# Kernel tuning notes

Hardware: AMD Instinct MI355X
Metric: run time of the kernel (lower is better)

The kernel has to match this reference:

```python
"""One layer of a hybrid autoregressive decoder trunk (parallel gated mixers, post-norm DeepNorm).

Inputs:
  x          (BATCH, SEQ, D_MODEL) float32  residual-stream input (embedding output)
  p          (DEPTH, BATCH, SEQ, 256) float32  per-layer input embeddings
  positions  (BATCH, SEQ) int32  token positions
  plus all learned parameters (per-layer ones stacked on a leading DEPTH axis).
Output:
  (BATCH, SEQ, D_MODEL) float32

Layer i (h = LayerNorm_emb(x) before the first layer):
  z = h @ W_in  -> columns split into [attn q | attn k | attn v | indexer q | indexer k |
                   indexer head weights | gMLP u | gMLP v | gate_attn | gate_gmlp]
  A = DSA sparse attention (lightning-indexer top-k, gathered keys, T5 relative bias)
  G = chunked causal gMLP spatial gating unit (8 groups x 128 ch, 128-position chunks)
  m = sigmoid(gate_attn) * (A @ W_A) + sigmoid(gate_gmlp) * (G @ W_G)
  h = LN1(alpha * h + m @ W_out)
  r = alpha * h + PEER(h)          (product-key retrieval over 128^2 single-neuron experts)
  h = LN2(r + sigmoid(r @ W_pg) * (p[i] @ W_pp))
"""
import math
import jax, jax.numpy as jnp
from jax import lax
import numpy as np

D_MODEL = 2048
BATCH = 1
SEQ = 8192
DEPTH = 1

N_ATTN_HEADS = 8
ATTN_HEAD_DIM = 128
ATTN_WIDTH = N_ATTN_HEADS * ATTN_HEAD_DIM
N_IDX_HEADS = 16
IDX_HEAD_DIM = 64
TOPK_MAX = 256
Q_BLOCK = 128

GMLP_CHUNK = 128
GMLP_GROUPS = 8
GMLP_GROUP_DIM = 128
GMLP_WIDTH = GMLP_GROUPS * GMLP_GROUP_DIM

N_REL_BUCKETS = 32
REL_MAX_DISTANCE = 128

PEER_HEADS = 8
PEER_N_KEYS = 128
PEER_N_EXPERTS = PEER_N_KEYS * PEER_N_KEYS
PEER_QUERY_DIM = 256
PEER_HALF = PEER_QUERY_DIM // 2
PEER_TOPK = 16
PEER_TOKEN_BLOCK = 128

PLE_DIM = 256

LN_EPS = 1e-5
DEEPNORM_ALPHA = (2.0 * DEPTH) ** 0.25
DEEPNORM_BETA = (8.0 * DEPTH) ** -0.25

IN_SPLITS = (ATTN_WIDTH, ATTN_WIDTH, ATTN_WIDTH, N_IDX_HEADS * IDX_HEAD_DIM, IDX_HEAD_DIM,
             N_IDX_HEADS, GMLP_WIDTH, GMLP_WIDTH, D_MODEL, D_MODEL)
IN_WIDTH = sum(IN_SPLITS)
IN_OFFSETS = tuple(int(o) for o in np.cumsum(IN_SPLITS)[:-1])


def layer_norm(x, g, b):
    xf = x.astype(jnp.float32)
    mu = jnp.mean(xf, axis=-1, keepdims=True)
    var = jnp.mean(jnp.square(xf - mu), axis=-1, keepdims=True)
    y = (xf - mu) * lax.rsqrt(var + LN_EPS)
    return (y * g.astype(jnp.float32) + b.astype(jnp.float32)).astype(x.dtype)


def rel_bucket(dist):
    n = jnp.maximum(dist, 0)
    max_exact = N_REL_BUCKETS // 2
    nf = jnp.maximum(n, 1).astype(jnp.float32)
    large = max_exact + (jnp.log(nf / max_exact) / math.log(REL_MAX_DISTANCE / max_exact)
                         * (N_REL_BUCKETS - max_exact)).astype(jnp.int32)
    large = jnp.minimum(large, N_REL_BUCKETS - 1)
    return jnp.where(n < max_exact, n, large)


def dsa_attention(q, k, v, q_idx, k_idx, w_idx, positions, rel_bias):
    B, S = positions.shape
    top_k = min(TOPK_MAX, S // 4)
    n_blk = S // Q_BLOCK
    f32 = jnp.float32

    def to_blocks(a):
        return jnp.moveaxis(a.reshape((B, n_blk, Q_BLOCK) + a.shape[2:]), 1, 0)

    k_idx_f = k_idx.astype(f32)
    gather = jax.vmap(lambda a, i: a[i])

    def block(args):
        qb, qib, wb, pb = args
        dots = jnp.einsum('bqhd,bsd->bqhs', qib.astype(f32), k_idx_f) * (IDX_HEAD_DIM ** -0.5)
        idx_score = jnp.einsum('bqh,bqhs->bqs', wb.astype(f32) * (N_IDX_HEADS ** -0.5),
                               jax.nn.relu(dots))
        causal = positions[:, None, :] <= pb[:, :, None]
        idx_score = jnp.where(causal, idx_score, -jnp.inf)
        _, sel = lax.top_k(idx_score, top_k)
        kg = gather(k, sel)
        vg = gather(v, sel)
        kpos = gather(positions, sel)
        dist = pb[:, :, None] - kpos
        bias = jnp.moveaxis(rel_bias[rel_bucket(dist)], -1, 2)
        logits = (jnp.einsum('bqhd,bqkhd->bqhk', qb, kg).astype(f32) * (ATTN_HEAD_DIM ** -0.5)
                  + bias.astype(f32))
        logits = jnp.where((dist >= 0)[:, :, None, :], logits, -jnp.inf)
        probs = jax.nn.softmax(logits, axis=-1).astype(v.dtype)
        return jnp.einsum('bqhk,bqkhd->bqhd', probs, vg)

    out = lax.map(block, (to_blocks(q), to_blocks(q_idx), to_blocks(w_idx), to_blocks(positions)))
    return jnp.moveaxis(out, 0, 1).reshape(B, S, ATTN_WIDTH)


def chunked_sgu(u, v, w_s, b_s, ln_g, ln_b):
    B, S, _ = u.shape
    u = jax.nn.gelu(u)
    v = layer_norm(jax.nn.gelu(v), ln_g, ln_b)
    n_chunk = S // GMLP_CHUNK
    vc = v.reshape(B, n_chunk, GMLP_CHUNK, GMLP_GROUPS, GMLP_GROUP_DIM)
    mask = jnp.tril(jnp.ones((GMLP_CHUNK, GMLP_CHUNK), dtype=bool))
    w = jnp.where(mask[None], w_s, jnp.zeros_like(w_s))
    mixed = jnp.einsum('gts,bnsgc->bntgc', w, vc) + b_s.T[None, None, :, :, None]
    return u * mixed.reshape(B, S, GMLP_WIDTH)


def peer_ffn(x, w_q, sub_keys, expert_u, expert_v):
    B, S, D = x.shape
    xt = x.reshape(B * S, D)
    q = (xt @ w_q).reshape(B * S, PEER_HEADS, 2, PEER_HALF).astype(jnp.float32)
    scores = jnp.einsum('nhpd,hpkd->nhpk', q, sub_keys.astype(jnp.float32))
    half_s, half_i = lax.top_k(scores, PEER_TOPK)
    cand = half_s[:, :, 0, :, None] + half_s[:, :, 1, None, :]
    cand = cand.reshape(B * S, PEER_HEADS, PEER_TOPK * PEER_TOPK)
    best_s, best_c = lax.top_k(cand, PEER_TOPK)
    i1 = jnp.take_along_axis(half_i[:, :, 0], best_c // PEER_TOPK, axis=-1)
    i2 = jnp.take_along_axis(half_i[:, :, 1], best_c % PEER_TOPK, axis=-1)
    experts = i1 * PEER_N_KEYS + i2
    gates = jax.nn.softmax(best_s, axis=-1).astype(x.dtype)
    n_blk = (B * S) // PEER_TOKEN_BLOCK

    def block(args):
        xb, eb, gb = args
        act = jax.nn.gelu(jnp.einsum('td,thkd->thk', xb, expert_u[eb]))
        return jnp.einsum('thk,thkd->td', gb * act, expert_v[eb])

    out = lax.map(block, (xt.reshape(n_blk, PEER_TOKEN_BLOCK, D),
                          experts.reshape(n_blk, PEER_TOKEN_BLOCK, PEER_HEADS, PEER_TOPK),
                          gates.reshape(n_blk, PEER_TOKEN_BLOCK, PEER_HEADS, PEER_TOPK)))
    return out.reshape(B, S, D)


def setup_inputs(seed: int = 0) -> dict:
    key = jax.random.key(seed)
    ks = jax.random.split(key, 32)
    f32 = jnp.float32
    nrm = lambda k, shape, s: jax.random.normal(k, shape, f32) * s
    L, D = DEPTH, D_MODEL
    return {
        'x': nrm(ks[0], (BATCH, SEQ, D), 1.0),
        'p': nrm(ks[1], (DEPTH, BATCH, SEQ, PLE_DIM), 1.0),
        'positions': jnp.broadcast_to(jnp.arange(SEQ, dtype=jnp.int32), (BATCH, SEQ)),
        'ln_emb_g': 1.0 + nrm(ks[2], (D,), 0.01),
        'ln_emb_b': nrm(ks[3], (D,), 0.01),
        'rel_bias': nrm(ks[4], (N_REL_BUCKETS, N_ATTN_HEADS), 0.5),
        'w_in': nrm(ks[5], (L, D, IN_WIDTH), D ** -0.5),
        'gmlp_ln_g': 1.0 + nrm(ks[6], (L, GMLP_WIDTH), 0.01),
        'gmlp_ln_b': nrm(ks[7], (L, GMLP_WIDTH), 0.01),
        'gmlp_w_s': nrm(ks[8], (L, GMLP_GROUPS, GMLP_CHUNK, GMLP_CHUNK), 0.5 * GMLP_CHUNK ** -0.5),
        'gmlp_b_s': 1.0 + nrm(ks[9], (L, GMLP_GROUPS, GMLP_CHUNK), 0.01),
        'w_br_attn': nrm(ks[10], (L, ATTN_WIDTH, D), DEEPNORM_BETA * ATTN_WIDTH ** -0.5),
        'w_br_gmlp': nrm(ks[11], (L, GMLP_WIDTH, D), DEEPNORM_BETA * GMLP_WIDTH ** -0.5),
        'w_mix_out': nrm(ks[12], (L, D, D), DEEPNORM_BETA * D ** -0.5),
        'ln1_g': 1.0 + nrm(ks[13], (L, D), 0.01),
        'ln1_b': nrm(ks[14], (L, D), 0.01),
        'peer_w_q': nrm(ks[15], (L, D, PEER_HEADS * PEER_QUERY_DIM), D ** -0.5),
        'peer_sub_keys': nrm(ks[16], (L, PEER_HEADS, 2, PEER_N_KEYS, PEER_HALF), PEER_HALF ** -0.5),
        'peer_u': nrm(ks[17], (L, PEER_N_EXPERTS, D), D ** -0.5),
        'peer_v': nrm(ks[18], (L, PEER_N_EXPERTS, D), DEEPNORM_BETA * PEER_HEADS ** -0.5),
        'ple_w_proj': nrm(ks[19], (L, PLE_DIM, D), DEEPNORM_BETA * PLE_DIM ** -0.5),
        'ple_w_gate': nrm(ks[20], (L, D, D), D ** -0.5),
        'ln2_g': 1.0 + nrm(ks[21], (L, D), 0.01),
        'ln2_b': nrm(ks[22], (L, D), 0.01),
    }


def reference(x, p, positions, ln_emb_g, ln_emb_b, rel_bias, w_in, gmlp_ln_g, gmlp_ln_b,
              gmlp_w_s, gmlp_b_s, w_br_attn, w_br_gmlp, w_mix_out, ln1_g, ln1_b, peer_w_q,
              peer_sub_keys, peer_u, peer_v, ple_w_proj, ple_w_gate, ln2_g, ln2_b):
    B, S, _ = x.shape
    h = layer_norm(x, ln_emb_g, ln_emb_b)
    for i in range(DEPTH):
        z = h @ w_in[i]
        q, k, v, qi, ki, wi, gu, gv, ga, gg = jnp.split(z, IN_OFFSETS, axis=-1)
        attn = dsa_attention(q.reshape(B, S, N_ATTN_HEADS, ATTN_HEAD_DIM),
                             k.reshape(B, S, N_ATTN_HEADS, ATTN_HEAD_DIM),
                             v.reshape(B, S, N_ATTN_HEADS, ATTN_HEAD_DIM),
                             qi.reshape(B, S, N_IDX_HEADS, IDX_HEAD_DIM),
                             ki, wi, positions, rel_bias)
        gm = chunked_sgu(gu, gv, gmlp_w_s[i], gmlp_b_s[i], gmlp_ln_g[i], gmlp_ln_b[i])
        merged = (jax.nn.sigmoid(ga) * (attn @ w_br_attn[i])
                  + jax.nn.sigmoid(gg) * (gm @ w_br_gmlp[i]))
        h = layer_norm(DEEPNORM_ALPHA * h + merged @ w_mix_out[i], ln1_g[i], ln1_b[i])
        r = DEEPNORM_ALPHA * h + peer_ffn(h, peer_w_q[i], peer_sub_keys[i], peer_u[i], peer_v[i])
        ple = jax.nn.sigmoid(r @ ple_w_gate[i]) * (p[i] @ ple_w_proj[i])
        h = layer_norm(r + ple, ln2_g[i], ln2_b[i])
    return h
```

## Files before the change

### kernel.hip

```cpp
#include <hip/hip_runtime.h>
#include <hip/hip_cooperative_groups.h>
#include <cstdio>
#include <cstdint>
namespace cg = cooperative_groups;
#ifndef MK_COOP
#define MK_COOP 1
#endif
#define DBG_NO_ATTN 0
#define DBG_ATTN_X2 0
#define DBG_PEER_X2 0
#define DBG_NO_PEER 0
#define DBG_NO_GMLP 0
#define DBG_GMLP_X2 0
#define DBG_PLE_S 1.0f
#define DBG_MIX_S 1.0f
#define DBG_ATTN_HI_S 1.0f
#define DBG_LOGIT_S 1.0f
#define DBG_NO_BIAS 0
#define DBG_REP_PHASE -1
#define DBG_REP_SUB 0
#define DBG_ALL_CG 0
#define DBG_PEER_NEXP 128
namespace pg8 {
#define PG8_LAS __attribute__((address_space(3)))
// ... 456 lines not shown
    }
};
struct EpiMerge {
    static constexpr bool PERM = true, AFTER_DRAIN = false;
    const bf16* gate; const float* T; bf16* O; int ldc;
    __device__ __forceinline__ void operator()(const f32x4 (&acc)[2][2][4][2], const Unit& u, int wr, int wc, int fr, int fq) const {
        const int row0 = u.pm * BM + wr * 64 + fr, col0 = u.pn * BM + wc * 32 + 8 * fq;
#pragma unroll
        for (int ai = 0; ai < 2; ++ai)
#pragma unroll
            for (int m = 0; m < 4; ++m) { const size_t off = (size_t)(row0 + ai * HALF + m * 16) * ldc + col0;
#pragma unroll
                for (int bj = 0; bj < 2; ++bj) { const v4u g = *(const GAS v4u*)(gate + off + bj * HALF);
                    const f32x4 t0 = *(const GAS f32x4*)(T + off + bj * HALF), t1 = *(const GAS f32x4*)(T + off + bj * HALF + 4);
                    f32x4 v0 = acc[ai][bj][m][0], v1 = acc[ai][bj][m][1];
                    v0[0] = t0[0] + v0[0] * bflo(g.x); v0[1] = t0[1] + v0[1] * bfhi(g.x); v0[2] = t0[2] + v0[2] * bflo(g.y); v0[3] = t0[3] + v0[3] * bfhi(g.y);
                    v1[0] = t1[0] + v1[0] * bflo(g.z); v1[1] = t1[1] + v1[1] * bfhi(g.z); v1[2] = t1[2] + v1[2] * bflo(g.w); v1[3] = t1[3] + v1[3] * bfhi(g.w);
                    v4u w; w.x = pk2(v0[0], v0[1]); w.y = pk2(v0[2], v0[3]); w.z = pk2(v1[0], v1[1]); w.w = pk2(v1[2], v1[3]);
                    *(GAS v4u*)(O + off + bj * HALF) = w; } }
    }
};
struct EpiMix {
    static constexpr bool PERM = false, AFTER_DRAIN = false;
    const float* x; const float* stats; const float* g; const float* b; float* Y; int ldc;
    __device__ __forceinline__ void operator()(const f32x4 (&acc)[2][2][4][2], const Unit& u, int wr, int wc, int fr, int fq) const {
        const int row0 = u.pm * BM + wr * 64 + fr, col0 = u.pn * BM + wc * 32 + 4 * fq;
        f32x4 gv[2][2], bv[2][2];
#pragma unroll
        for (int bj = 0; bj < 2; ++bj)
#pragma unroll
            for (int n = 0; n < 2; ++n) { gv[bj][n] = *(const GAS f32x4*)(g + col0 + bj * HALF + n * 16); bv[bj][n] = *(const GAS f32x4*)(b + col0 + bj * HALF + n * 16); }
#pragma unroll
        for (int ai = 0; ai < 2; ++ai)
#pragma unroll
            for (int m = 0; m < 4; ++m) { const int r = row0 + ai * HALF + m * 16; const size_t off = (size_t)r * ldc + col0;
                const float mean = stats[2 * r], rstd = stats[2 * r + 1];
#pragma unroll
                for (int bj = 0; bj < 2; ++bj)
#pragma unroll
                    for (int n = 0; n < 2; ++n) { const f32x4 xv = *(const GAS f32x4*)(x + off + bj * HALF + n * 16);
                        const f32x4 h = (xv - mean) * rstd * gv[bj][n] + bv[bj][n];
                        *(GAS f32x4*)(Y + off + bj * HALF + n * 16) = h * ALPHA + acc[ai][bj][m][n] * DBG_MIX_S; } }
    }
};
struct EpiF32 {
    static constexpr bool PERM = false, AFTER_DRAIN = false;
    float* Y; int ldc;
    __device__ __forceinline__ void operator()(const f32x4 (&acc)[2][2][4][2], const Unit& u, int wr, int wc, int fr, int fq) const {
        const int row0 = u.pm * BM + wr * 64 + fr, col0 = u.pn * BM + wc * 32 + 4 * fq;
#pragma unroll
        for (int ai = 0; ai < 2; ++ai)
#pragma unroll
            for (int m = 0; m < 4; ++m) { const size_t off = (size_t)(row0 + ai * HALF + m * 16) * ldc + col0;
#pragma unroll
                for (int bj = 0; bj < 2; ++bj)
#pragma unroll
                    for (int n = 0; n < 2; ++n) *(GAS f32x4*)(Y + off + bj * HALF + n * 16) = acc[ai][bj][m][n]; }
    }
};
struct EpiPle {
    static constexpr bool PERM = false, AFTER_DRAIN = false;
    const float* R; const float* T2; float* Y; int ldc;
    __device__ __forceinline__ void operator()(const f32x4 (&acc)[2][2][4][2], const Unit& u, int wr, int wc, int fr, int fq) const {
        const int row0 = u.pm * BM + wr * 64 + fr, col0 = u.pn * BM + wc * 32 + 4 * fq;
#pragma unroll
        for (int ai = 0; ai < 2; ++ai)
#pragma unroll
            for (int m = 0; m < 4; ++m) { const size_t off = (size_t)(row0 + ai * HALF + m * 16) * ldc + col0;
#pragma unroll
                for (int bj = 0; bj < 2; ++bj)
#pragma unroll
                    for (int n = 0; n < 2; ++n) { const f32x4 rv = *(const GAS f32x4*)(R + off + bj * HALF + n * 16), tv = *(const GAS f32x4*)(T2 + off + bj * HALF + n * 16);
                        const f32x4 a = acc[ai][bj][m][n]; f32x4 o;
#pragma unroll
                        for (int e = 0; e < 4; ++e) o[e] = rv[e] + DBG_PLE_S * sigmoidf_(a[e]) * tv[e];
                        *(GAS f32x4*)(Y + off + bj * HALF + n * 16) = o; } }
    }
};
}

__device__ __forceinline__ f32x16 mfma32(bf16x8 a, bf16x8 b, f32x16 c) { return __builtin_amdgcn_mfma_f32_32x32x16_bf16(a, b, c, 0, 0, 0); }
__device__ __forceinline__ void unpack8(const v4u a, float (&x)[8]) { x[0] = bflo(a.x); x[1] = bfhi(a.x); x[2] = bflo(a.y); x[3] = bfhi(a.y); x[4] = bflo(a.z); x[5] = bfhi(a.z); x[6] = bflo(a.w); x[7] = bfhi(a.w); }

__device__ __forceinline__ void gmlp_unit(Frame& F, int unit) {
    const int n = unit >> 3, g = unit & 7, row0 = n * 128;
    const bf16* gvb = (const bf16*)(F.ws + WS_GV); const bf16* gub = (const bf16*)(F.ws + WS_GU); bf16* gm = (bf16*)(F.ws + WS_GM);
    LAS float* st = (LAS float*)F.lds;
    LAS bf16* VT = (LAS bf16*)(F.lds + 1024);
    for (int i = 0; i < 16; ++i) { const int r = F.wave * 16 + i;
        const GAS v4u* rp = (const GAS v4u*)(gvb + (size_t)(row0 + r) * GW);
        const v4u a = rp[F.lane], b = rp[64 + F.lane];
        float x[16]; { float t0[8], t1[8]; unpack8(a, t0); unpack8(b, t1);
#pragma unroll
            for (int e = 0; e < 8; ++e) { x[e] = t0[e]; x[8 + e] = t1[e]; } }
        float s = 0.f;
#pragma unroll
        for (int e = 0; e < 16; ++e) s += x[e];
        const float mean = wave_sum(s) * (1.f / GW); float s2 = 0.f;
#pragma unroll
        for (int e = 0; e < 16; ++e) { const float d = x[e] - mean; s2 += d * d; }
        const float rstd = 1.f / sqrtf(wave_sum(s2) * (1.f / GW) + LN_EPS);
        if (F.lane == 0) { st[2 * r] = mean; st[2 * r + 1] = rstd; } }
    __syncthreads();
    const float* lg = F.in(7) + g * 128; const float* lb = F.in(8) + g * 128;
#pragma unroll
    for (int i = 0; i < 4; ++i) { const int id = F.tid + 512 * i, s = id >> 4, c8 = id & 15;
        const v4u a = *(const GAS v4u*)(gvb + (size_t)(row0 + s) * GW + g * 128 + c8 * 8);
        float x[8]; unpack8(a, x);
        const float mean = st[2 * s], rstd = st[2 * s + 1];
        const f32x4 g0 = *(const GAS f32x4*)(lg + c8 * 8), g1 = *(const GAS f32x4*)(lg + c8 * 8 + 4), b0 = *(const GAS f32x4*)(lb + c8 * 8), b1 = *(const GAS f32x4*)(lb + c8 * 8 + 4);
#pragma unroll
        for (int e = 0; e < 8; ++e) { const float gg = e < 4 ? g0[e & 3] : g1[e & 3], bb = e < 4 ? b0[e & 3] : b1[e & 3];
            VT[(c8 * 8 + e) * 136 + s] = (bf16)f2bf((x[e] - mean) * rstd * gg + bb); } }
    __syncthreads();
    const int r = F.lane & 31, hh = F.lane >> 5, tt = F.wave >> 1, ct0 = (F.wave & 1) * 2;
    f32x16 acc0, acc1;
#pragma unroll
    for (int e = 0; e < 16; ++e) { acc0[e] = 0.f; acc1[e] = 0.f; }
    const float* wsm = F.in(9) + (size_t)g * 128 * 128;
    const int t = tt * 32 + r;
    for (int ks = 0; ks < (tt + 1) * 2; ++ks) {
        const int k0 = ks * 16 + 8 * hh;
        const f32x4 w0 = *(const GAS f32x4*)(wsm + t * 128 + k0), w1 = *(const GAS f32x4*)(wsm + t * 128 + k0 + 4);
        float wv[8] = {w0.x, w0.y, w0.z, w0.w, w1.x, w1.y, w1.z, w1.w};
#pragma unroll
        for (int e = 0; e < 8; ++e) if (k0 + e > t) wv[e] = 0.f;
        v4u ap; ap.x = pk2(wv[0], wv[1]); ap.y = pk2(wv[2], wv[3]); ap.z = pk2(wv[4], wv[5]); ap.w = pk2(wv[6], wv[7]);
        const bf16x8 A = __builtin_bit_cast(bf16x8, ap);
        const bf16x8 B0 = *(const LAS bf16x8*)(VT + (ct0 * 32 + r) * 136 + k0), B1 = *(const LAS bf16x8*)(VT + ((ct0 + 1) * 32 + r) * 136 + k0);
        acc0 = mfma32(A, B0, acc0); acc1 = mfma32(A, B1, acc1);
    }
    const float* bs = F.in(10) + g * 128;
#pragma unroll
    for (int reg = 0; reg < 16; ++reg) { const int tr = tt * 32 + (reg & 3) + 8 * (reg >> 2) + 4 * hh; const float bsv = bs[tr];
        const size_t o0 = (size_t)(row0 + tr) * GW + g * 128 + ct0 * 32 + r;
#if DBG_GMLP_X2
        acc0[reg] *= 2.f; acc1[reg] *= 2.f;
#endif
#if DBG_NO_GMLP
        acc0[reg] = 0.f; acc1[reg] = 0.f;
#endif
        gm[o0] = (bf16)f2bf(bf2f(gub[o0]) * (acc0[reg] + bsv));
        gm[o0 + 32] = (bf16)f2bf(bf2f(gub[o0 + 32]) * (acc1[reg] + bsv)); }
    __syncthreads();
}

__device__ __constant__ unsigned char REL_BUCKET[128] = {0, 1, 2, 3, 4, 5, 6, 7, 8, 9, 10, 11, 12, 13, 14, 15, 16, 16, 16, 17, 17, 18, 18, 18, 19, 19, 19, 20, 20, 20, 20, 21, 21, 21, 21, 22, 22, 22, 22, 22, 23, 23, 23, 23, 23, 23, 24, 24, 24, 24, 24, 24, 25, 25, 25, 25, 25, 25, 25, 26, 26, 26, 26, 26, 26, 26, 26, 27, 27, 27, 27, 27, 27, 27, 27, 27, 27, 28, 28, 28, 28, 28, 28, 28, 28, 28, 28, 29, 29, 29, 29, 29, 29, 29, 29, 29, 29, 29, 29, 30, 30, 30, 30, 30, 30, 30, 30, 30, 30, 30, 30, 30, 30, 31, 31, 31, 31, 31, 31, 31, 31, 31, 31, 31, 31, 31, 31, 31};
constexpr int KI_PITCH = 144;
constexpr unsigned NEG_KEY = 0x007FFFFFu;
__device__ __forceinline__ int mbcnt64(unsigned long long m) { return __builtin_amdgcn_mbcnt_hi((unsigned)(m >> 32), __builtin_amdgcn_mbcnt_lo((unsigned)m, 0u)); }

#define IDX_LOAD_TILE(t_) do { _Pragma("unroll") for (int i_ = 0; i_ < 4; ++i_) { const int id_ = F.tid + 512 * i_; \
    stg[i_] = *(const GAS v4u*)(kiwi + (size_t)((t_) * 256 + (id_ >> 3)) * 256 + (id_ & 7) * 8); } } while (0)

__device__ __forceinline__ void idx_unit(Frame& F, int unit) {
    const int q0 = unit * 16;
    const int kend = ((q0 + 15) / 32 + 1) * 32;
    const int nkt = (kend + 255) >> 8;
    const bf16* qi = (const bf16*)(F.ws + WS_QI); const bf16* kiwi = (const bf16*)(F.ws + WS_KIWI);
    const int* pos = (const int*)F.in(2);
    float* scr = (F.bid < 128) ? F.out + (size_t)F.bid * (16 * 8192) : (float*)(F.ws + WS_SC) + (size_t)(F.bid - 128) * (16 * 8192);
    const int r = F.lane & 31, hh = F.lane >> 5;
    const int wq = q0 + 2 * F.wave;
    for (int repA = 0; repA < (DBG_REP_SUB == 1 ? 2 : 1); ++repA) {
        const int aq = wq + ((r >> 2) & 1), ah = (r & 3) + 4 * (r >> 3);
        bf16x8 Af[4];
#pragma unroll
        for (int s = 0; s < 4; ++s) Af[s] = *(const GAS bf16x8*)(qi + (size_t)aq * 1024 + ah * 64 + s * 16 + 8 * hh);
        float wgt[16];
        { const v4u a = *(const GAS v4u*)(kiwi + (size_t)(wq + hh) * 256 + 64), b = *(const GAS v4u*)(kiwi + (size_t)(wq + hh) * 256 + 72);
          float t0[8], t1[8]; unpack8(a, t0); unpack8(b, t1);
#pragma unroll
          for (int e = 0; e < 8; ++e) { wgt[e] = t0[e]; wgt[8 + e] = t1[e]; } }
        const int qpos = pos[wq + hh];
        float* srow = scr + (size_t)(2 * F.wave + hh) * 8192;
        v4u stg[4];
        IDX_LOAD_TILE(0);
        for (int t = 0; t < nkt; ++t) {
            __syncthreads();
#pragma unroll
            for (int i = 0; i < 4; ++i) { const int id = F.tid + 512 * i; *(LAS v4u*)(F.lds + (id >> 3) * KI_PITCH + (id & 7) * 16) = stg[i]; }
            __syncthreads();
            if (t + 1 < nkt) IDX_LOAD_TILE(t + 1);
            for (int sub = 0; sub < 8; ++sub) {
                const int key0 = t * 256 + sub * 32;
                if (key0 >= kend) break;
                f32x16 acc;
#pragma unroll
                for (int e = 0; e < 16; ++e) acc[e] = 0.f;
#pragma unroll
                for (int s = 0; s < 4; ++s) { const bf16x8 B = *(const LAS bf16x8*)(F.lds + (sub * 32 + r) * KI_PITCH + s * 32 + hh * 16); acc = mfma32(Af[s], B, acc); }
                float sc = 0.f;
#pragma unroll
                for (int e = 0; e < 16; ++e) sc += wgt[e] * fmaxf(acc[e], 0.f);
                const int key = key0 + r; const int kp = pos[key];
                srow[key] = (kp <= qpos) ? sc : -__builtin_inff();
            }
        }
    }
    __threadfence(); __syncthreads();
    unsigned long long* maskg = (unsigned long long*)(F.ws + WS_MASK);
    const int kw = 128 * ((q0 >> 7) + 1);
#pragma unroll 1
    for (int qq = 0; qq < (DBG_REP_SUB == 2 ? 4 : 2); ++qq) {
        const int qrow = wq + (qq & 1);
        const float* sr = scr + (size_t)(2 * F.wave + (qq & 1)) * 8192;
        unsigned key[128];
        int ln1 = F.lane; asm volatile("" : "+v"(ln1));
        int ke1 = kend; asm volatile("" : "+s"(ke1));
        const float* srl = sr + ln1;
#pragma unroll
        for (int j = 0; j < 128; ++j) { key[j] = 0x007FFFFEu; if (j * 64 < ke1) key[j] = __builtin_bit_cast(unsigned, __builtin_nontemporal_load(srl + j * 64)); }
        __builtin_amdgcn_sched_barrier(0);
#pragma unroll
        for (int j = 0; j < 128; ++j) { const unsigned u = key[j]; unsigned k = (u & 0x80000000u) ? ~u : (u | 0x80000000u); if (j * 64 + ln1 >= ke1) k = 0u; key[j] = k; }
        unsigned thr = 0u;
        for (int bit = 31; bit >= 16; --bit) { const unsigned cand = thr | (1u << bit); int c0 = 0, c1 = 0, c2 = 0, c3 = 0;
            int ke = kend; asm volatile("" : "+s"(ke));
#pragma unroll
            for (int jb = 0; jb < 16; ++jb) { if (jb * 512 < ke) {
                    c0 += (key[jb * 8 + 0] >= cand) ? 1 : 0; c1 += (key[jb * 8 + 1] >= cand) ? 1 : 0; c2 += (key[jb * 8 + 2] >= cand) ? 1 : 0; c3 += (key[jb * 8 + 3] >= cand) ? 1 : 0;
                    c0 += (key[jb * 8 + 4] >= cand) ? 1 : 0; c1 += (key[jb * 8 + 5] >= cand) ? 1 : 0; c2 += (key[jb * 8 + 6] >= cand) ? 1 : 0; c3 += (key[jb * 8 + 7] >= cand) ? 1 : 0; }
                __builtin_amdgcn_sched_barrier(0); }
            int c = (c0 + c1) + (c2 + c3);
#pragma unroll
            for (int o = 1; o < 64; o <<= 1) c += __shfl_xor(c, o);
            if (c >= TOPK) thr = cand; }
        const unsigned thr_hi = thr + 0x10000u;
        int ngt = 0;
        int ke3 = kend; asm volatile("" : "+s"(ke3));
#pragma unroll
        for (int jb = 0; jb < 16; ++jb) { if (jb * 512 < ke3) {
#pragma unroll
                for (int jj = 0; jj < 8; ++jj) ngt += __builtin_popcountll(__ballot(key[jb * 8 + jj] >= thr_hi && key[jb * 8 + jj] > NEG_KEY)); }
            __builtin_amdgcn_sched_barrier(0); }
        const int need = TOPK - ngt;
        int tie_seen = 0;
        int ke4 = kw; asm volatile("" : "+s"(ke4));
        unsigned long long mw0 = 0ull, mw1 = 0ull;
#pragma unroll
        for (int j = 0; j < 128; ++j) { if (j * 64 < ke4) {
            const bool valid = key[j] > NEG_KEY, gt = valid && key[j] >= thr_hi, eq = valid && key[j] >= thr && key[j] < thr_hi;
            const unsigned long long meq = __ballot(eq);
            const bool take = gt || (eq && (tie_seen + mbcnt64(meq)) < need);
            tie_seen += __builtin_popcountll(meq);
            const unsigned long long m = __ballot(take);
            if (F.lane == (j & 63)) { if (j < 64) mw0 = m; else mw1 = m; } }
            __builtin_amdgcn_sched_barrier(0); }
        if (F.lane * 64 < kw) maskg[(size_t)qrow * 128 + F.lane] = mw0;
        if ((64 + F.lane) * 64 < kw) maskg[(size_t)qrow * 128 + 64 + F.lane] = mw1;
    }
}

typedef short s16x4 __attribute__((ext_vector_type(4)));
__device__ __forceinline__ f32x4 mfma16(bf16x8 a, bf16x8 b, f32x4 c) { return __builtin_amdgcn_mfma_f32_16x16x32_bf16(a, b, c, 0, 0, 0); }
constexpr int ATT_KP = 272, ATT_VP = 288;
constexpr int ATT_KB = 64 * ATT_KP, ATT_VB = 64 * ATT_VP;
constexpr int ATT_VOFF = 2 * ATT_KB, ATT_TAB = ATT_VOFF + 2 * ATT_VB;

#define ATT_LOAD_TILE(t_) do { _Pragma("unroll") for (int i_ = 0; i_ < 2; ++i_) { const int c_ = F.tid + 512 * i_; \
    const bf16* gp_ = kvb + (size_t)((t_) * 64 + (c_ >> 4)) * 2048 + head * 128 + (c_ & 15) * 8; \
    kst[i_] = *(const GAS v4u*)gp_; vst[i_] = *(const GAS v4u*)(gp_ + 1024); } } while (0)

#define ATT_TILE_BODY(NEAR_) \
        LAS unsigned char* Kb = F.lds + (t & 1) * ATT_KB; LAS unsigned char* Vb = F.lds + ATT_VOFF + (t & 1) * ATT_VB; \
        _Pragma("unroll") \
        for (int i = 0; i < 2; ++i) { const int c = F.tid + 512 * i; *(LAS v4u*)(Kb + (c >> 4) * ATT_KP + (c & 15) * 16) = kst[i]; *(LAS v4u*)(Vb + (c >> 4) * ATT_VP + (c & 15) * 16) = vst[i]; } \
        __syncthreads(); \
        const unsigned long long mw = mw_next; \
        if (t + 1 < ntiles) { ATT_LOAD_TILE(t + 1); mw_next = maskg[(size_t)qrow * 128 + t + 1]; } \
 \
        f32x4 S[4]; bf16x8 Kf[4][4]; \
        _Pragma("unroll") \
        for (int st = 0; st < 4; ++st) \
        _Pragma("unroll") \
            for (int ks = 0; ks < 4; ++ks) Kf[st][ks] = *(const LAS bf16x8*)(Kb + (16 * st + qi) * ATT_KP + (ks * 32 + 8 * g) * 2); \
        _Pragma("unroll") \
        for (int st = 0; st < 4; ++st) S[st] = (f32x4){0.f, 0.f, 0.f, 0.f}; \
        _Pragma("unroll") \
        for (int ks = 0; ks < 4; ++ks) \
        _Pragma("unroll") \
            for (int st = 0; st < 4; ++st) S[st] = mfma16(Kf[st][ks], Qf[ks], S[st]); \
 \
 \
        const unsigned mlo = (unsigned)(mw >> (4 * g)), mhi = (unsigned)((mw >> (4 * g)) >> 32); \
        float psum = 0.f; \
        _Pragma("unroll") \
        for (int st = 0; st < 4; ++st) \
        _Pragma("unroll") \
            for (int r = 0; r < 4; ++r) { const int bit = 16 * st + 4 * g + r; float s = S[st][r]; \
                if (NEAR_) { const int dist = qps - pos[t * 64 + bit]; if (dist >= 0 && dist < 128) s += tab[dist]; } \
                s = fminf(fmaxf(s, -120.f), 120.f); \
                const unsigned word = st < 2 ? mlo : mhi; const unsigned sel = word & (1u << ((16 * st + r) & 31)); \
                const float p = sel ? __builtin_amdgcn_exp2f(s) : 0.f; \
                S[st][r] = p; psum += p; } \
        lsum += psum; \
 \
        bf16x8 Pf[2]; \
        _Pragma("unroll") \
        for (int kk = 0; kk < 2; ++kk) { v4u w; w.x = pk2(S[2 * kk][0], S[2 * kk][1]); w.y = pk2(S[2 * kk][2], S[2 * kk][3]); w.z = pk2(S[2 * kk + 1][0], S[2 * kk + 1][1]); w.w = pk2(S[2 * kk + 1][2], S[2 * kk + 1][3]); \
            Pf[kk] = __builtin_bit_cast(bf16x8, w); } \
 \
        _Pragma("unroll") \
        for (int dt = 0; dt < 8; ++dt) \
        _Pragma("unroll") \
            for (int kk = 0; kk < 2; ++kk) { \
                LAS unsigned char* ap = Vb + (32 * kk + 4 * g + (qi >> 2)) * ATT_VP + (16 * dt + 4 * (qi & 3)) * 2; \
                const s16x4 a0 = __builtin_amdgcn_ds_read_tr16_b64_v4i16((LAS s16x4*)ap), a1 = __builtin_amdgcn_ds_read_tr16_b64_v4i16((LAS s16x4*)(ap + 16 * ATT_VP)); \
                const bf16x8 A = (bf16x8){a0[0], a0[1], a0[2], a0[3], a1[0], a1[1], a1[2], a1[3]}; \
                O[dt] = mfma16(A, Pf[kk], O[dt]); } \


__device__ __forceinline__ void attn_unit(Frame& F, int qb, int head) {
    const bf16* qg = (const bf16*)(F.ws + WS_Q); const bf16* kvb = (const bf16*)(F.ws + WS_KV);
    const unsigned long long* maskg = (const unsigned long long*)(F.ws + WS_MASK);
    const int* pos = (const int*)F.in(2);
    const int qi = F.lane & 15, g = F.lane >> 4;
    const int qrow = qb * 128 + F.wave * 16 + qi;
    LAS float* tab = (LAS float*)(F.lds + ATT_TAB);
    __syncthreads();
    if (F.tid < 128) { const float* relb = F.in(5); tab[F.tid] = (relb[(int)REL_BUCKET[F.tid] * 8 + head] - relb[31 * 8 + head]) * 1.4426950408889634f; }
    bf16x8 Qf[4];
#pragma unroll
    for (int ks = 0; ks < 4; ++ks) Qf[ks] = *(const GAS bf16x8*)(qg + (size_t)qrow * 1024 + head * 128 + ks * 32 + 8 * g);
    const int qps = pos[qrow];
    const int qpmin = pos[qb * 128 + F.wave * 16];
    f32x4 O[8];
#pragma unroll
    for (int d = 0; d < 8; ++d) O[d] = (f32x4){0.f, 0.f, 0.f, 0.f};
    float lsum = 0.f;
    const int ntiles = 2 * (qb + 1);
    int tnear = ntiles;
    while (tnear > 0 && (qpmin - pos[(tnear - 1) * 64 + 63]) < 113) --tnear;
    v4u kst[2], vst[2];
    ATT_LOAD_TILE(0);
    unsigned long long mw_next = maskg[(size_t)qrow * 128];
    int t = 0;
    for (; t < tnear; ++t) { ATT_TILE_BODY(false) }
    for (; t < ntiles; ++t) { ATT_TILE_BODY(true) }
    lsum += __shfl_xor(lsum, 16); lsum += __shfl_xor(lsum, 32);
    const float inv = 1.f / lsum;
    bf16* op = (bf16*)(F.ws + WS_ATT) + (size_t)qrow * 1024 + head * 128 + 4 * g;
#pragma unroll
    for (int dt = 0; dt < 8; ++dt) { v2u w; w.x = pk2(O[dt][0] * inv, O[dt][1] * inv); w.y = pk2(O[dt][2] * inv, O[dt][3] * inv); *(GAS v2u*)(op + 16 * dt) = w; }
}

__device__ __forceinline__ float unsortable(unsigned k) { return __builtin_bit_cast(float, (k & 0x80000000u) ? (k & 0x7fffffffu) : ~k); }
#define DOT2(a, b, c) dot2bf((a), (b), (c))
template <int N> __device__ __forceinline__ void bitonic_desc(unsigned (&k)[N]) {
#pragma unroll
    for (int size = 2; size <= N; size <<= 1)
#pragma unroll
        for (int stride = size >> 1; stride > 0; stride >>= 1)
#pragma unroll
            for (int i = 0; i < N; ++i) { const int l = i ^ stride;
                if (l > i) { const bool desc = (i & size) == 0; const unsigned hi = k[i] > k[l] ? k[i] : k[l], lo = k[i] > k[l] ? k[l] : k[i]; k[i] = desc ? hi : lo; k[l] = desc ? lo : hi; } }
}

__device__ __forceinline__ void peer_unit(Frame& F, int unit) {
    const int tok0 = unit * 32;
    const bf16* pq = (const bf16*)(F.ws + WS_PQ); const bf16* subk = (const bf16*)(F.ws + WS_SUBK);
    LAS float* topS = (LAS float*)F.lds; LAS int* topI = (LAS int*)(F.lds + 32768);
    LAS int* esel = (LAS int*)(F.lds + 65536); LAS float* ew = (LAS float*)(F.lds + 81920); LAS float* eu = (LAS float*)(F.lds + 98304);
    const int r = F.lane & 31, hh = F.lane >> 5;
    for (int repAB = 0; repAB < (DBG_REP_SUB == 3 ? 2 : 1); ++repAB) {
#ifndef NO_A
    {
        const int h = F.wave;
        for (int p = 0; p < 2; ++p) {
            const int hp = h * 2 + p;
            bf16x8 Bq[8];
#pragma unroll
            for (int ks = 0; ks < 8; ++ks) Bq[ks] = *(const GAS bf16x8*)(pq + (size_t)(tok0 + r) * 2048 + hp * 128 + ks * 16 + 8 * hh);
            unsigned key[64];
#pragma unroll
            for (int kt = 0; kt < 4; ++kt) { f32x16 acc;
#pragma unroll
                for (int e = 0; e < 16; ++e) acc[e] = 0.f;
#pragma unroll
                for (int ks = 0; ks < 8; ++ks) { const bf16x8 A = *(const GAS bf16x8*)(subk + ((size_t)hp * 128 + kt * 32 + r) * 128 + ks * 16 + 8 * hh); acc = mfma32(A, Bq[ks], acc); }
#pragma unroll
                for (int e = 0; e < 16; ++e) key[kt * 16 + e] = sortable(acc[e]);
                __builtin_amdgcn_sched_barrier(0); }
            unsigned thr = 0u;
            for (int bit = 31; bit >= 16; --bit) { const unsigned cand = thr | (1u << bit); int c = 0;
#pragma unroll
                for (int i = 0; i < 64; ++i) c += (key[i] >= cand) ? 1 : 0;
                c += __shfl_xor(c, 32);
                if (c >= PE_TOPK) thr = cand; }
            int ngt = 0, neq = 0;
            const unsigned thr_hi = thr + 0x10000u;
#pragma unroll
            for (int i = 0; i < 64; ++i) { ngt += (key[i] >= thr_hi) ? 1 : 0; neq += (key[i] >= thr && key[i] < thr_hi) ? 1 : 0; }
            const int pgt = __shfl_xor(ngt, 32), peq = __shfl_xor(neq, 32);
            int pg = hh ? pgt : 0, pe = ngt + pgt + (hh ? peq : 0);
            LAS float* ls = topS + ((r * 8 + h) * 2 + p) * 16; LAS int* li = topI + ((r * 8 + h) * 2 + p) * 16;
            unsigned thr2 = thr; asm volatile("" : "+v"(thr2)); const unsigned thr2_hi = thr2 + 0x10000u;
#pragma unroll
            for (int kt = 0; kt < 4; ++kt)
#pragma unroll
                for (int e = 0; e < 16; ++e) { const unsigned k = key[kt * 16 + e]; const int kidx = kt * 32 + (e & 3) + 8 * (e >> 2) + 4 * hh;
                    if (k >= thr2_hi) { ls[pg] = unsortable(k); li[pg] = kidx; ++pg; }
                    else if (k >= thr2) { if (pe < PE_TOPK) { ls[pe] = unsortable(k); li[pe] = kidx; } ++pe; } }
// ... 243 lines not shown
```

Baseline: 2.220 ms.

## Pack indexer scores as 16-bit sortable keys and radix-select with packed SIMD

The indexer now writes each score as a truncated 16-bit sortable key, two per 32-bit word, into a scratch buffer half the previous size. It double-buffers the key tile in LDS and computes two 32-key MFMA blocks per step. The top-k threshold search becomes a 16-bit radix select using packed saturating subtracts, so each lane holds half as many registers and scans half as many words. Truncating scores to 16 bits coarsens tie handling, which could change which keys are selected compared with the full-precision reference.

```diff
diff --git a/kernel.hip b/kernel.hip
--- a/kernel.hip
+++ b/kernel.hip
@@ -632,14 +632,17 @@
 
 #define IDX_LOAD_TILE(t_) do { _Pragma("unroll") for (int i_ = 0; i_ < 4; ++i_) { const int id_ = F.tid + 512 * i_; \
     stg[i_] = *(const GAS v4u*)(kiwi + (size_t)((t_) * 256 + (id_ >> 3)) * 256 + (id_ & 7) * 8); } } while (0)
+typedef short s16x2 __attribute__((ext_vector_type(2)));
+typedef unsigned short u16x2 __attribute__((ext_vector_type(2)));
+constexpr int KI_TILE = 256 * KI_PITCH;
 
 __device__ __forceinline__ void idx_unit(Frame& F, int unit) {
     const int q0 = unit * 16;
-    const int kend = ((q0 + 15) / 32 + 1) * 32;
-    const int nkt = (kend + 255) >> 8;
+    const int kend = ((q0 + 15) / 128 + 1) * 128;
+    const int nkt = (kend + 255) >> 8, nreg = kend >> 7;
     const bf16* qi = (const bf16*)(F.ws + WS_QI); const bf16* kiwi = (const bf16*)(F.ws + WS_KIWI);
     const int* pos = (const int*)F.in(2);
-    float* scr = (F.bid < 128) ? F.out + (size_t)F.bid * (16 * 8192) : (float*)(F.ws + WS_SC) + (size_t)(F.bid - 128) * (16 * 8192);
+    unsigned* scr = (unsigned*)(F.ws + WS_SC) + (size_t)F.bid * (16 * 4096);
     const int r = F.lane & 31, hh = F.lane >> 5;
     const int wq = q0 + 2 * F.wave;
     for (int repA = 0; repA < (DBG_REP_SUB == 1 ? 2 : 1); ++repA) {
@@ -653,82 +656,100 @@
 #pragma unroll
           for (int e = 0; e < 8; ++e) { wgt[e] = t0[e]; wgt[8 + e] = t1[e]; } }
         const int qpos = pos[wq + hh];
-        float* srow = scr + (size_t)(2 * F.wave + hh) * 8192;
+        unsigned* srow = scr + (size_t)(2 * F.wave + hh) * 4096;
         v4u stg[4];
         IDX_LOAD_TILE(0);
+        __syncthreads();
         for (int t = 0; t < nkt; ++t) {
-            __syncthreads();
-#pragma unroll
-            for (int i = 0; i < 4; ++i) { const int id = F.tid + 512 * i; *(LAS v4u*)(F.lds + (id >> 3) * KI_PITCH + (id & 7) * 16) = stg[i]; }
+            LAS unsigned char* kb = F.lds + (t & 1) * KI_TILE;
+#pragma unroll
+            for (int i = 0; i < 4; ++i) { const int id = F.tid + 512 * i; *(LAS v4u*)(kb + (id >> 3) * KI_PITCH + (id & 7) * 16) = stg[i]; }
             __syncthreads();
             if (t + 1 < nkt) IDX_LOAD_TILE(t + 1);
-            for (int sub = 0; sub < 8; ++sub) {
-                const int key0 = t * 256 + sub * 32;
-                if (key0 >= kend) break;
-                f32x16 acc;
-#pragma unroll
-                for (int e = 0; e < 16; ++e) acc[e] = 0.f;
-#pragma unroll
-                for (int s = 0; s < 4; ++s) { const bf16x8 B = *(const LAS bf16x8*)(F.lds + (sub * 32 + r) * KI_PITCH + s * 32 + hh * 16); acc = mfma32(Af[s], B, acc); }
-                float sc = 0.f;
-#pragma unroll
-                for (int e = 0; e < 16; ++e) sc += wgt[e] * fmaxf(acc[e], 0.f);
-                const int key = key0 + r; const int kp = pos[key];
-                srow[key] = (kp <= qpos) ? sc : -__builtin_inff();
+#pragma unroll
+            for (int step = 0; step < 4; ++step) {
+                const int sA = (step & 1) + 4 * (step >> 1), keyA = t * 256 + sA * 32 + r;
+                if (t * 256 + (step >> 1) * 128 < kend) {
+                    f32x16 accA, accB;
+#pragma unroll
+                    for (int e = 0; e < 16; ++e) { accA[e] = 0.f; accB[e] = 0.f; }
+#pragma unroll
+                    for (int s = 0; s < 4; ++s) { const bf16x8 BA = *(const LAS bf16x8*)(kb + (sA * 32 + r) * KI_PITCH + s * 32 + hh * 16), BB = *(const LAS bf16x8*)(kb + ((sA + 2) * 32 + r) * KI_PITCH + s * 32 + hh * 16);
+                        accA = mfma32(Af[s], BA, accA); accB = mfma32(Af[s], BB, accB); }
+                    float scA = 0.f, scB = 0.f;
+#pragma unroll
+                    for (int e = 0; e < 16; ++e) { scA += wgt[e] * fmaxf(accA[e], 0.f); scB += wgt[e] * fmaxf(accB[e], 0.f); }
+                    if (pos[keyA] > qpos) scA = -__builtin_inff();
+                    if (pos[keyA + 64] > qpos) scB = -__builtin_inff();
+                    const unsigned kA = (sortable(scA) >> 16) ^ 0x8000u, kB = (sortable(scB) >> 16) ^ 0x8000u;
+                    srow[(2 * t + (step >> 1)) * 64 + (step & 1) * 32 + r] = kA | (kB << 16);
+                }
             }
         }
     }
-    __threadfence(); __syncthreads();
+    __syncthreads();
     unsigned long long* maskg = (unsigned long long*)(F.ws + WS_MASK);
-    const int kw = 128 * ((q0 >> 7) + 1);
 #pragma unroll 1
     for (int qq = 0; qq < (DBG_REP_SUB == 2 ? 4 : 2); ++qq) {
         const int qrow = wq + (qq & 1);
-        const float* sr = scr + (size_t)(2 * F.wave + (qq & 1)) * 8192;
-        unsigned key[128];
+        const unsigned* sr = scr + (size_t)(2 * F.wave + (qq & 1)) * 4096;
+        unsigned kv[64];
         int ln1 = F.lane; asm volatile("" : "+v"(ln1));
-        int ke1 = kend; asm volatile("" : "+s"(ke1));
-        const float* srl = sr + ln1;
-#pragma unroll
-        for (int j = 0; j < 128; ++j) { key[j] = 0x007FFFFEu; if (j * 64 < ke1) key[j] = __builtin_bit_cast(unsigned, __builtin_nontemporal_load(srl + j * 64)); }
-        __builtin_amdgcn_sched_barrier(0);
-#pragma unroll
-        for (int j = 0; j < 128; ++j) { const unsigned u = key[j]; unsigned k = (u & 0x80000000u) ? ~u : (u | 0x80000000u); if (j * 64 + ln1 >= ke1) k = 0u; key[j] = k; }
-        unsigned thr = 0u;
-        for (int bit = 31; bit >= 16; --bit) { const unsigned cand = thr | (1u << bit); int c0 = 0, c1 = 0, c2 = 0, c3 = 0;
-            int ke = kend; asm volatile("" : "+s"(ke));
-#pragma unroll
-            for (int jb = 0; jb < 16; ++jb) { if (jb * 512 < ke) {
-                    c0 += (key[jb * 8 + 0] >= cand) ? 1 : 0; c1 += (key[jb * 8 + 1] >= cand) ? 1 : 0; c2 += (key[jb * 8 + 2] >= cand) ? 1 : 0; c3 += (key[jb * 8 + 3] >= cand) ? 1 : 0;
-                    c0 += (key[jb * 8 + 4] >= cand) ? 1 : 0; c1 += (key[jb * 8 + 5] >= cand) ? 1 : 0; c2 += (key[jb * 8 + 6] >= cand) ? 1 : 0; c3 += (key[jb * 8 + 7] >= cand) ? 1 : 0; }
+        int nr1 = nreg; asm volatile("" : "+s"(nr1));
+        const unsigned* srl = sr + ln1;
+#pragma unroll
+        for (int j = 0; j < 64; ++j) { kv[j] = 0x80008000u; if (j < nr1) kv[j] = __builtin_nontemporal_load(srl + j * 64); }
+        unsigned thr_u = 0u; const int slots = nreg * 128;
+        for (int bit = 15; bit >= 0; --bit) { const unsigned cand_u = thr_u | (1u << bit); const unsigned cs_ = (cand_u ^ 0x8000u) & 0xffffu; const s16x2 c2 = __builtin_bit_cast(s16x2, cs_ | (cs_ << 16));
+            u16x2 a0 = {0, 0}, a1 = {0, 0}, a2 = {0, 0}, a3 = {0, 0};
+            int nr2 = nreg; asm volatile("" : "+s"(nr2));
+#pragma unroll
+            for (int jb = 0; jb < 8; ++jb) { if (jb * 8 < nr2) {
+#pragma unroll
+                    for (int jj = 0; jj < 8; jj += 4) {
+                        a0 += __builtin_bit_cast(u16x2, __builtin_elementwise_sub_sat(__builtin_bit_cast(s16x2, kv[jb * 8 + jj + 0]), c2)) >> 15;
+                        a1 += __builtin_bit_cast(u16x2, __builtin_elementwise_sub_sat(__builtin_bit_cast(s16x2, kv[jb * 8 + jj + 1]), c2)) >> 15;
+                        a2 += __builtin_bit_cast(u16x2, __builtin_elementwise_sub_sat(__builtin_bit_cast(s16x2, kv[jb * 8 + jj + 2]), c2)) >> 15;
+                        a3 += __builtin_bit_cast(u16x2, __builtin_elementwise_sub_sat(__builtin_bit_cast(s16x2, kv[jb * 8 + jj + 3]), c2)) >> 15; } }
                 __builtin_amdgcn_sched_barrier(0); }
-            int c = (c0 + c1) + (c2 + c3);
-#pragma unroll
-            for (int o = 1; o < 64; o <<= 1) c += __shfl_xor(c, o);
-            if (c >= TOPK) thr = cand; }
-        const unsigned thr_hi = thr + 0x10000u;
+            const u16x2 as_ = (a0 + a1) + (a2 + a3);
+            int lt = (int)as_[0] + (int)as_[1];
+#pragma unroll
+            for (int o = 1; o < 64; o <<= 1) lt += __shfl_xor(lt, o);
+            const int visited = ((nreg + 7) >> 3) * 8 * 128;
+            const int ge = visited - lt;
+            if (ge >= TOPK) thr_u = cand_u; }
+        (void)slots;
+        const int NEGS = (int)(short)(0x007Fu ^ 0x8000u);
+        int thr_s = (int)(short)((thr_u ^ 0x8000u) & 0xffffu);
+        const bool all_valid = thr_u <= 0x007Fu;
+        if (all_valid) thr_s = NEGS;
         int ngt = 0;
-        int ke3 = kend; asm volatile("" : "+s"(ke3));
-#pragma unroll
-        for (int jb = 0; jb < 16; ++jb) { if (jb * 512 < ke3) {
-#pragma unroll
-                for (int jj = 0; jj < 8; ++jj) ngt += __builtin_popcountll(__ballot(key[jb * 8 + jj] >= thr_hi && key[jb * 8 + jj] > NEG_KEY)); }
+        { int nr3 = nreg; asm volatile("" : "+s"(nr3));
+#pragma unroll
+          for (int jb = 0; jb < 8; ++jb) { if (jb * 8 < nr3) {
+#pragma unroll
+                  for (int jj = 0; jj < 8; ++jj) { const int lo = (int)(short)(kv[jb * 8 + jj] & 0xffffu), hi = (int)kv[jb * 8 + jj] >> 16;
+                      ngt += __builtin_popcountll(__ballot(lo > thr_s)) + __builtin_popcountll(__ballot(hi > thr_s)); } }
+              __builtin_amdgcn_sched_barrier(0); } }
+        const int need = all_valid ? 0 : TOPK - ngt;
+        int tie_seen = 0;
+        int nr4 = nreg; asm volatile("" : "+s"(nr4));
+        unsigned long long mw0 = 0ull, mw1 = 0ull;
+#pragma unroll
+        for (int j = 0; j < 64; ++j) { if (j < nr4) {
+#pragma unroll
+            for (int h = 0; h < 2; ++h) { const int x = h ? ((int)kv[j] >> 16) : (int)(short)(kv[j] & 0xffffu);
+                const bool gt = x > thr_s, eq = (x == thr_s) && !all_valid;
+                const unsigned long long meq = __ballot(eq);
+                const bool take = gt || (eq && (tie_seen + mbcnt64(meq)) < need);
+                tie_seen += __builtin_popcountll(meq);
+                const unsigned long long m = __ballot(take);
+                const int w = 2 * j + h;
+                if (F.lane == (w & 63)) { if (w < 64) mw0 = m; else mw1 = m; } } }
             __builtin_amdgcn_sched_barrier(0); }
-        const int need = TOPK - ngt;
-        int tie_seen = 0;
-        int ke4 = kw; asm volatile("" : "+s"(ke4));
-        unsigned long long mw0 = 0ull, mw1 = 0ull;
-#pragma unroll
-        for (int j = 0; j < 128; ++j) { if (j * 64 < ke4) {
-            const bool valid = key[j] > NEG_KEY, gt = valid && key[j] >= thr_hi, eq = valid && key[j] >= thr && key[j] < thr_hi;
-            const unsigned long long meq = __ballot(eq);
-            const bool take = gt || (eq && (tie_seen + mbcnt64(meq)) < need);
-            tie_seen += __builtin_popcountll(meq);
-            const unsigned long long m = __ballot(take);
-            if (F.lane == (j & 63)) { if (j < 64) mw0 = m; else mw1 = m; } }
-            __builtin_amdgcn_sched_barrier(0); }
-        if (F.lane * 64 < kw) maskg[(size_t)qrow * 128 + F.lane] = mw0;
-        if ((64 + F.lane) * 64 < kw) maskg[(size_t)qrow * 128 + 64 + F.lane] = mw1;
+        if (F.lane < 2 * nreg) maskg[(size_t)qrow * 128 + F.lane] = mw0;
+        if (64 + F.lane < 2 * nreg) maskg[(size_t)qrow * 128 + 64 + F.lane] = mw1;
     }
 }
 
```

Result: faster. 2.073 ms (-6.6%).
